# Performance work log

Hardware: AMD Instinct MI355X
Metric: run time of the kernel (lower is better)

## Reference

```python
import math
import jax, jax.numpy as jnp
from jax import lax

D_MODEL = 1024
BATCH = 16
SEQ = 256
DEPTH = 2
DEC_BATCH = 4
DEC_SEQ = 2048
PAST_LEN = 256

GRID_W = 64
HEAD_DIM = 64
GQA_Q_HEADS = 8
GQA_KV_HEADS = 2
MLA_HEADS = 8
MLA_Q_RANK = 384
MLA_KV_RANK = 256
MLA_NOPE = 64
MLA_ROPE = 32
MLA_V = 64
HY_CH = 512
HY_ORDER = 2
HY_BANDS = 8
HY_EMB = 1 + 2 * HY_BANDS
HY_FFN = 64
HY_TARGET = 1e-2
HY_FAST_DECAY_PCT = 0.3
HY_SLOW_DECAY_PCT = 1.5
N_BRANCH = 3
BRANCH_W = 512
FFN_DIM = 2816
ROPE_THETA = 10000.0
Q_BLOCK = 128
EPS = 1e-6
MOD_CHUNKS = 6
SPLIT_SIZES = (GQA_Q_HEADS * HEAD_DIM, GQA_KV_HEADS * HEAD_DIM, GQA_KV_HEADS * HEAD_DIM,
               MLA_Q_RANK, MLA_KV_RANK, MLA_ROPE, 3 * HY_CH, N_BRANCH * D_MODEL)
IN_COLS = sum(SPLIT_SIZES)


def _split_points():
    pts, acc = [], 0
    for s in SPLIT_SIZES[:-1]:
        acc += s
        pts.append(acc)
    return pts


def rms_norm(x, g):
    xf = x.astype(jnp.float32)
    y = xf * lax.rsqrt(jnp.mean(xf * xf, axis=-1, keepdims=True) + EPS)
    return (y * g.astype(jnp.float32)).astype(x.dtype)


def grid_rope(L, rot_dim):
    rows = L // GRID_W
    row = jnp.repeat(jnp.arange(rows, dtype=jnp.float32), GRID_W)
    col = jnp.tile(jnp.arange(GRID_W, dtype=jnp.float32), rows)
    axis_dim = rot_dim // 2
    inv = ROPE_THETA ** (-jnp.arange(0, axis_dim, 2, dtype=jnp.float32) / axis_dim)
    ang = jnp.concatenate([row[:, None] * inv, col[:, None] * inv], axis=-1)
    return jnp.cos(ang), jnp.sin(ang)


def apply_rope(x, rope):
    cos, sin = rope
    shp = x.shape
    xr = x.astype(jnp.float32).reshape(shp[:-1] + (shp[-1] // 2, 2))
    x0, x1 = xr[..., 0], xr[..., 1]
    c = cos[:, None, :]
    s = sin[:, None, :]
    out = jnp.stack([x0 * c - x1 * s, x0 * s + x1 * c], axis=-1).reshape(shp)
    return out.astype(x.dtype)


def blocked_attention(q, k, v, scale):
    B, Lq, H, Dk = q.shape
    Hkv = k.shape[2]
    G = H // Hkv
    Dv = v.shape[-1]
    nb = Lq // Q_BLOCK
    qb = jnp.moveaxis(q.reshape(B, nb, Q_BLOCK, Hkv, G, Dk), 1, 0)

    def one_block(qblk):
        s = jnp.einsum("bqhgd,bkhd->bhgqk", qblk, k, preferred_element_type=jnp.float32) * scale
        p = jax.nn.softmax(s, axis=-1).astype(v.dtype)
        return jnp.einsum("bhgqk,bkhd->bqhgd", p, v)

    o = lax.map(one_block, qb)
    return jnp.moveaxis(o, 0, 1).reshape(B, Lq, H, Dv)


def dwconv3(x, w, b):
    xp = jnp.pad(x, ((0, 0), (1, 1), (0, 0)))
    return xp[:, :-2] * w[0] + xp[:, 1:-1] * w[1] + xp[:, 2:] * w[2] + b


def hyena_filters(L, w1, b1, w2, b2, w3, freq):
    f32 = jnp.float32
    t = jnp.arange(L, dtype=f32)
    tn = t / max(L - 1, 1)
    bands = jnp.linspace(1e-4, HY_BANDS - 1, HY_BANDS, dtype=f32)
    ang = (2.0 * math.pi / L) * t[:, None] * bands[None, :]
    z = jnp.concatenate([tn[:, None], jnp.cos(ang), -jnp.sin(ang)], axis=-1)
    freq = freq.astype(f32)
    h = jnp.sin(freq[0] * (z @ w1.astype(f32) + b1.astype(f32)))
    h = jnp.sin(freq[1] * (h @ w2.astype(f32) + b2.astype(f32)))
    h = (h @ w3.astype(f32)).reshape(L, 2, HY_ORDER, HY_CH)
    min_decay = math.log(HY_TARGET) / HY_FAST_DECAY_PCT
    max_decay = math.log(HY_TARGET) / HY_SLOW_DECAY_PCT
    deltas = jnp.abs(jnp.linspace(min_decay, max_decay, HY_CH, dtype=f32))
    window = jnp.exp(-tn[:, None] * deltas[None, :])
    h = h * window[:, None, None, :]
    fwd = h[:, 0]
    bwd = h[1:, 1]
    l1 = jnp.sum(jnp.abs(fwd), axis=0) + jnp.sum(jnp.abs(bwd), axis=0) + EPS
    fwd = fwd / l1
    bwd = bwd / l1
    kern = jnp.concatenate([fwd, jnp.zeros((1, HY_ORDER, HY_CH), f32), bwd[::-1]], axis=0)
    return jnp.fft.rfft(kern, axis=0)


def long_conv(u, kf):
    L = u.shape[1]
    uf = jnp.fft.rfft(u.astype(jnp.float32), n=2 * L, axis=1)
    return jnp.fft.irfft(uf * kf[None], n=2 * L, axis=1)[:, :L].astype(u.dtype)


def hyena_branch(hy_in, lp):
    L = hy_in.shape[1]
    u = dwconv3(hy_in, lp["hy_short_w"], lp["hy_short_b"])
    v, x1, x2 = jnp.split(u, 3, axis=-1)
    kf = hyena_filters(L, lp["hy_w1"], lp["hy_b1"], lp["hy_w2"], lp["hy_b2"], lp["hy_w3"], lp["hy_freq"])
    z = v
    for n, gate in enumerate((x1, x2)):
        z = gate * (long_conv(z, kf[:, n]) + lp["hy_bias"][n] * z)
    return z


def token_mixers(h, lp, ctx_cache, rope_a, rope_b):
    B, L, _ = h.shape
    proj = h @ lp["w_in"]
    q_a, k_a, v_a, cq, ckv, kpe, hy_in, gates = jnp.split(proj, _split_points(), axis=-1)
    q_a = rms_norm(q_a.reshape(B, L, GQA_Q_HEADS, HEAD_DIM), lp["gqa_q_norm"])
    k_a = rms_norm(k_a.reshape(B, L, GQA_KV_HEADS, HEAD_DIM), lp["gqa_k_norm"])
    v_a = v_a.reshape(B, L, GQA_KV_HEADS, HEAD_DIM)
    cq = rms_norm(cq, lp["mla_q_norm"])
    q_b = (cq @ lp["mla_w_uq"]).reshape(B, L, MLA_HEADS, MLA_NOPE + MLA_ROPE)
    q_nope, q_pe = q_b[..., :MLA_NOPE], q_b[..., MLA_NOPE:]
    ckv = rms_norm(ckv, lp["mla_kv_norm"])
    kpe = kpe[:, :, None, :]
    if ctx_cache is None:
        new_ctx = (k_a, v_a, ckv, kpe[:, :, 0])
        keys_a, vals_a, ckv_all, kpe_all = k_a, v_a, ckv, kpe
    else:
        new_ctx = None
        q_a = apply_rope(q_a, rope_a)
        q_pe = apply_rope(q_pe, rope_b)
        c_k, c_v, c_ckv, c_kpe = ctx_cache
        keys_a = jnp.concatenate([c_k, apply_rope(k_a, rope_a)], axis=1)
        vals_a = jnp.concatenate([c_v, v_a], axis=1)
        ckv_all = jnp.concatenate([c_ckv, ckv], axis=1)
        kpe_all = jnp.concatenate([c_kpe[:, :, None, :], apply_rope(kpe, rope_b)], axis=1)
    o_a = blocked_attention(q_a, keys_a, vals_a, HEAD_DIM ** -0.5).reshape(B, L, BRANCH_W)
    kv = (ckv_all @ lp["mla_w_ukv"]).reshape(B, -1, MLA_HEADS, MLA_NOPE + MLA_V)
    k_b = jnp.concatenate([kv[..., :MLA_NOPE], jnp.broadcast_to(kpe_all, kv.shape[:-1] + (MLA_ROPE,))], axis=-1)
    q_b = jnp.concatenate([q_nope, q_pe], axis=-1)
    o_b = blocked_attention(q_b, k_b, kv[..., MLA_NOPE:], (MLA_NOPE + MLA_ROPE) ** -0.5).reshape(B, L, BRANCH_W)
    o_c = hyena_branch(hy_in, lp)
    branches = jnp.einsum("nblc,ncd->nbld", jnp.stack([o_a, o_b, o_c]), lp["w_branch"])
    g = jax.nn.sigmoid(gates.reshape(B, L, N_BRANCH, D_MODEL))
    merged = jnp.einsum("blnd,nbld->bld", g, branches)
    return merged @ lp["w_out"], new_ctx


def conv_ffn(h, lp):
    u = dwconv3(h @ lp["ffn_up"], lp["ffn_conv_w"], lp["ffn_conv_b"])
    a, g = jnp.split(u, 2, axis=-1)
    return (jax.nn.silu(g) * a) @ lp["ffn_down"]


def trunk_layer(x, cond, lp, ctx_cache, rope_a, rope_b):
    mod = (jax.nn.silu(cond) @ lp["w_mod"] + lp["b_mod"])[:, None, :]
    sh1, sc1, g1, sh2, sc2, g2 = jnp.split(mod, MOD_CHUNKS, axis=-1)
    h = rms_norm(x, lp["norm1"]) * (1 + sc1) + sh1
    o, new_ctx = token_mixers(h, lp, ctx_cache, rope_a, rope_b)
    x = x + g1 * o
    h = rms_norm(x, lp["norm2"]) * (1 + sc2) + sh2
    x = x + g2 * conv_ffn(h, lp)
    return x, new_ctx


def setup_inputs(seed: int = 0) -> dict:
    key = jax.random.key(seed)
    keys = iter(jax.random.split(key, 48))
    f32 = jnp.float32
    D = D_MODEL

    def nrm(shape, scale):
        return jax.random.normal(next(keys), shape, f32) * scale

    def gain(shape):
        return 1.0 + nrm(shape, 0.05)

    return {
        "x_prompt": nrm((BATCH, SEQ, D), 1.0),
        "x_sample": nrm((DEC_BATCH, DEC_SEQ, D), 1.0),
        "cache_gqa_k": nrm((DEC_BATCH, DEPTH, PAST_LEN, GQA_KV_HEADS, HEAD_DIM), 1.0),
        "cache_gqa_v": nrm((DEC_BATCH, DEPTH, PAST_LEN, GQA_KV_HEADS, HEAD_DIM), 1.0),
        "cache_mla_ckv": nrm((DEC_BATCH, DEPTH, PAST_LEN, MLA_KV_RANK), 1.0),
        "cache_mla_kpe": nrm((DEC_BATCH, DEPTH, PAST_LEN, MLA_ROPE), 1.0),
        "c": nrm((DEC_BATCH, D), 1.0),
        "c_ctx": nrm((D,), 1.0),
        "w_mod": nrm((DEPTH, D, MOD_CHUNKS * D), 0.5 * D ** -0.5),
        "b_mod": nrm((DEPTH, MOD_CHUNKS * D), 0.01),
        "norm1": gain((DEPTH, D)),
        "norm2": gain((DEPTH, D)),
        "w_in": nrm((DEPTH, D, IN_COLS), D ** -0.5),
        "gqa_q_norm": gain((DEPTH, HEAD_DIM)),
        "gqa_k_norm": gain((DEPTH, HEAD_DIM)),
        "mla_q_norm": gain((DEPTH, MLA_Q_RANK)),
        "mla_kv_norm": gain((DEPTH, MLA_KV_RANK)),
        "mla_w_uq": nrm((DEPTH, MLA_Q_RANK, MLA_HEADS * (MLA_NOPE + MLA_ROPE)), MLA_Q_RANK ** -0.5),
        "mla_w_ukv": nrm((DEPTH, MLA_KV_RANK, MLA_HEADS * (MLA_NOPE + MLA_V)), MLA_KV_RANK ** -0.5),
        "hy_short_w": nrm((DEPTH, 3, 3 * HY_CH), 3 ** -0.5),
        "hy_short_b": nrm((DEPTH, 3 * HY_CH), 0.02),
        "hy_w1": nrm((DEPTH, HY_EMB, HY_FFN), HY_EMB ** -0.5),
        "hy_b1": nrm((DEPTH, HY_FFN), 0.1),
        "hy_w2": nrm((DEPTH, HY_FFN, HY_FFN), HY_FFN ** -0.5),
        "hy_b2": nrm((DEPTH, HY_FFN), 0.1),
        "hy_w3": nrm((DEPTH, HY_FFN, 2 * HY_ORDER * HY_CH), HY_FFN ** -0.5),
        "hy_freq": gain((DEPTH, 2, HY_FFN)),
        "hy_bias": nrm((DEPTH, HY_ORDER, HY_CH), 0.5),
        "w_branch": nrm((DEPTH, N_BRANCH, BRANCH_W, D), BRANCH_W ** -0.5),
        "w_out": nrm((DEPTH, D, D), D ** -0.5),
        "ffn_up": nrm((DEPTH, D, 2 * FFN_DIM), D ** -0.5),
        "ffn_conv_w": nrm((DEPTH, 3, 2 * FFN_DIM), 3 ** -0.5),
        "ffn_conv_b": nrm((DEPTH, 2 * FFN_DIM), 0.02),
        "ffn_down": nrm((DEPTH, FFN_DIM, D), FFN_DIM ** -0.5),
        "final_norm": gain((D,)),
    }


def reference(x_prompt, x_sample, cache_gqa_k, cache_gqa_v, cache_mla_ckv, cache_mla_kpe, c, c_ctx,
              w_mod, b_mod, norm1, norm2, w_in, gqa_q_norm, gqa_k_norm, mla_q_norm, mla_kv_norm,
              mla_w_uq, mla_w_ukv, hy_short_w, hy_short_b, hy_w1, hy_b1, hy_w2, hy_b2, hy_w3, hy_freq,
              hy_bias, w_branch, w_out, ffn_up, ffn_conv_w, ffn_conv_b, ffn_down, final_norm):
    L_lat = x_sample.shape[1]
    rope_a = grid_rope(L_lat, HEAD_DIM)
    rope_b = grid_rope(L_lat, MLA_ROPE)
    xp = x_prompt
# ... rest of the reference not shown
```

## Files before the change

### kernel.hip

```cpp
#include <hip/hip_runtime.h>
#include <hip/hip_cooperative_groups.h>
#include <cstdio>
#include <cstdint>
namespace cg = cooperative_groups;
namespace pg8 {
#define PG8_LAS __attribute__((address_space(3)))
typedef unsigned short bf16_t;
typedef short bf16x8 __attribute__((ext_vector_type(8)));
typedef float f32x4 __attribute__((ext_vector_type(4)));
typedef unsigned u32x4 __attribute__((ext_vector_type(4)));
constexpr int BM = 256, BK = 64, HALF = 128, HTB = HALF * BK * 2  , STAGE_BYTES = 8 * HTB, NXCD = 8, WGM = 8;

__host__ __device__ __forceinline__ int lds_byte(int r, int c) { const int st = (r >> 4) * 2 + (c >> 5), rr = r & 15, cc = c & 31, ob = rr * 64 + cc * 2; return st * 1024 + (ob ^ (((ob >> 9) & 1) << 5)); }
__host__ __device__ __forceinline__ void stage_rc(int b, int& R, int& C) { const int st = b / 1024, sb = b % 1024, swz = sb ^ (((sb >> 9) & 1) << 5); R = (st >> 1) * 16 + swz / 64; C = (st & 1) * 32 + (swz % 64) / 2; }
__host__ __device__ __forceinline__ int perm32(int rho) { const int n = rho >> 4, i = rho & 15; return 8 * (i >> 2) + 4 * n + (i & 3); }

struct Unit { int pm, pn; };
struct Gemm { const bf16_t* A; const bf16_t* Bt; int M, N, K, lda, ldb; };

struct StaticOrder {
    int nM, nN, nwg, G, c;
    __host__ __device__ void init(int M, int N, int G_, int c_) { nM = M / BM; nN = N / BM; nwg = nM * nN; G = G_; c = c_; }
    __host__ __device__ bool next(int i, Unit& u) const {
        const long L = (long)i * G + c; if (L >= nwg) return false;
        int wgid = (int)L; { const int q = nwg / NXCD, r = nwg % NXCD, xcd = wgid % NXCD, off = wgid / NXCD; wgid = (xcd < r ? xcd * (q + 1) : r * (q + 1) + (xcd - r) * q) + off; }
        const int nig = WGM * nN, gid = wgid / nig, fm = gid * WGM, gsz = (nM - fm) < WGM ? (nM - fm) : WGM;
        u.pm = fm + ((wgid % nig) % gsz); u.pn = (wgid % nig) / gsz; return true;
    }
    __device__ __forceinline__ void a_ready(const Unit&) const {}
    __device__ __forceinline__ void done(const Unit&) const {}
};

#ifndef GAS
#define GAS __attribute__((address_space(1)))
#endif
typedef float f32x2v __attribute__((ext_vector_type(2)));
typedef __bf16 bf16x2v __attribute__((ext_vector_type(2)));
__device__ __forceinline__ unsigned cvt_pk_bf16(float lo, float hi) { const f32x2v v = {lo, hi}; const bf16x2v b = __builtin_convertvector(v, bf16x2v); return __builtin_bit_cast(unsigned, b); }
__device__ __forceinline__ float sigm(float x) { return __builtin_amdgcn_rcpf(1.f + __expf(-x)); }
#define EPI_FOR _Pragma("unroll") for (int ai = 0; ai < 2; ++ai) _Pragma("unroll") for (int m = 0; m < 4; ++m) _Pragma("unroll") for (int bj = 0; bj < 2; ++bj)

template <int ACT  > struct EpiStore {
    static constexpr bool PERM = true, AFTER_DRAIN = false;
    bf16_t* O; int ld;
    __device__ __forceinline__ void operator()(const f32x4 (&acc)[2][2][4][2], const Unit& u, int wr, int wc, int fr, int fq) const {
        const int row0 = u.pm * BM + wr * 64 + fr, col0 = u.pn * BM + wc * 32 + 8 * fq;
        EPI_FOR { f32x4 v0 = acc[ai][bj][m][0], v1 = acc[ai][bj][m][1];
            if (ACT == 1) { v0 = (f32x4){sigm(v0[0]), sigm(v0[1]), sigm(v0[2]), sigm(v0[3])}; v1 = (f32x4){sigm(v1[0]), sigm(v1[1]), sigm(v1[2]), sigm(v1[3])}; }
            u32x4 w; w.x = cvt_pk_bf16(v0[0], v0[1]); w.y = cvt_pk_bf16(v0[2], v0[3]); w.z = cvt_pk_bf16(v1[0], v1[1]); w.w = cvt_pk_bf16(v1[2], v1[3]);
            *(GAS u32x4*)(O + (size_t)(row0 + ai * HALF + m * 16) * ld + col0 + bj * HALF) = w; }
    }
};
struct EpiSeg {
    static constexpr bool PERM = true, AFTER_DRAIN = false;
    bf16_t *QA, *KV, *CQ, *CKV, *HY;
    __device__ __forceinline__ void operator()(const f32x4 (&acc)[2][2][4][2], const Unit& u, int wr, int wc, int fr, int fq) const {
        bf16_t* base; int ld, coff; const int pn = u.pn;
        if (pn < 2) { base = QA; ld = 512; coff = 256 * pn; } else if (pn == 2) { base = KV; ld = 256; coff = 0; } else if (pn < 5) { base = CQ; ld = 512; coff = 256 * (pn - 3); }
        else if (pn == 5) { base = CKV; ld = 256; coff = 0; } else { base = HY; ld = 1536; coff = 256 * (pn - 6); }
        const int row0 = u.pm * BM + wr * 64 + fr, col0 = coff + wc * 32 + 8 * fq;
        EPI_FOR { const f32x4 v0 = acc[ai][bj][m][0], v1 = acc[ai][bj][m][1];
            u32x4 w; w.x = cvt_pk_bf16(v0[0], v0[1]); w.y = cvt_pk_bf16(v0[2], v0[3]); w.z = cvt_pk_bf16(v1[0], v1[1]); w.w = cvt_pk_bf16(v1[2], v1[3]);
            *(GAS u32x4*)(base + (size_t)(row0 + ai * HALF + m * 16) * ld + col0 + bj * HALF) = w; }
    }
};
template <int MODE  > struct EpiMerge {
    static constexpr bool PERM = true, AFTER_DRAIN = false;
    const bf16_t* S; float* Macc; bf16_t* Mbf;
    __device__ __forceinline__ void operator()(const f32x4 (&acc)[2][2][4][2], const Unit& u, int wr, int wc, int fr, int fq) const {
        const int row0 = u.pm * BM + wr * 64 + fr, col0 = u.pn * BM + wc * 32 + 8 * fq;
        EPI_FOR { const size_t off = (size_t)(row0 + ai * HALF + m * 16) * 1024 + col0 + bj * HALF;
            const u32x4 sw = *(const GAS u32x4*)(S + off);
            f32x4 s0 = (f32x4){__uint_as_float(sw.x << 16), __uint_as_float(sw.x & 0xffff0000u), __uint_as_float(sw.y << 16), __uint_as_float(sw.y & 0xffff0000u)};
            f32x4 s1 = (f32x4){__uint_as_float(sw.z << 16), __uint_as_float(sw.z & 0xffff0000u), __uint_as_float(sw.w << 16), __uint_as_float(sw.w & 0xffff0000u)};
            f32x4 v0 = acc[ai][bj][m][0] * s0, v1 = acc[ai][bj][m][1] * s1;
            if (MODE >= 1) { v0 = v0 + *(const GAS f32x4*)(Macc + off); v1 = v1 + *(const GAS f32x4*)(Macc + off + 4); }
            if (MODE <= 1) { *(GAS f32x4*)(Macc + off) = v0; *(GAS f32x4*)(Macc + off + 4) = v1; }
            else { u32x4 w; w.x = cvt_pk_bf16(v0[0], v0[1]); w.y = cvt_pk_bf16(v0[2], v0[3]); w.z = cvt_pk_bf16(v1[0], v1[1]); w.w = cvt_pk_bf16(v1[2], v1[3]); *(GAS u32x4*)(Mbf + off) = w; } }
    }
};
struct EpiResid {
    static constexpr bool PERM = true, AFTER_DRAIN = false;
    float* X; const float* gate;
    __device__ __forceinline__ void operator()(const f32x4 (&acc)[2][2][4][2], const Unit& u, int wr, int wc, int fr, int fq) const {
        const int row0 = u.pm * BM + wr * 64 + fr, col0 = u.pn * BM + wc * 32 + 8 * fq;
        const int mrow = (u.pm < 16) ? 0 : 1 + ((u.pm - 16) >> 3);
        const float* gp = gate + (size_t)mrow * 6144 + col0;
        f32x4 g[2][2];
#pragma unroll
        for (int bj = 0; bj < 2; ++bj) { g[bj][0] = *(const GAS f32x4*)(gp + bj * HALF); g[bj][1] = *(const GAS f32x4*)(gp + bj * HALF + 4); }
        EPI_FOR { float* xp = X + (size_t)(row0 + ai * HALF + m * 16) * 1024 + col0 + bj * HALF;
            const f32x4 x0 = *(const GAS f32x4*)xp, x1 = *(const GAS f32x4*)(xp + 4);
            *(GAS f32x4*)xp = x0 + g[bj][0] * acc[ai][bj][m][0]; *(GAS f32x4*)(xp + 4) = x1 + g[bj][1] * acc[ai][bj][m][1]; }
    }
};

template <class Epi, class Sched, bool ALIGN_EPI = false, bool SP2 = false>
__device__ __forceinline__ void gemm_phase(PG8_LAS unsigned char* lds, const Gemm g, const Sched& S, const Epi& E) {
    int tid_l = threadIdx.x; asm volatile("" : "+v"(tid_l));
    const int tid = tid_l, wid = __builtin_amdgcn_readfirstlane(tid >> 6), lane = tid & 63, wr = wid >> 2, wc = wid & 3, fr = lane & 15, fq = lane >> 4;
    const int K = g.K, nt = K / BK;
    unsigned voffA[2], voffB[2];
#pragma unroll
    for (int i = 0; i < 2; ++i) { int R, C; stage_rc(tid * 16 + i * 8192, R, C); const int Rb = Epi::PERM ? ((R & ~31) + perm32(R & 31)) : R;
        voffA[i] = (unsigned)(R * g.lda + C) * 2u; voffB[i] = (unsigned)(Rb * g.ldb + C) * 2u; }
    const size_t kstep = (size_t)(BK * 2);
    const size_t hstepA = (size_t)HALF * g.lda * 2, hstepB = (size_t)HALF * g.ldb * 2;
    const size_t tstepA = 2 * hstepA, tstepB = 2 * hstepB;
    const unsigned ldsw = (unsigned)wid * 1024u;
    const int aoff = lds_byte(wr * 64 + fr, fq * 8), boff = lds_byte(wc * 32 + fr, fq * 8);
#define PG8_SA(b, h) (((b) * 2 + (h)) * HTB)
#define PG8_SB(b, h) ((4 + (b) * 2 + (h)) * HTB)
#define PG8_STAGE(bufoff, gbase, voff) do { _Pragma("unroll") for (int _i = 0; _i < 2; ++_i) \
        __builtin_amdgcn_global_load_lds((const unsigned*)((const char*)(gbase) + (voff)[_i]), (PG8_LAS unsigned*)(lds + (bufoff) + ldsw + _i * 8192), 16, 0, 0); } while (0)
#define PG8_LDA(dst, b, h) do { _Pragma("unroll") for (int m = 0; m < 4; ++m) _Pragma("unroll") for (int k = 0; k < 2; ++k) dst[m][k] = *(const PG8_LAS bf16x8*)(lds + PG8_SA(b, h) + aoff + m * 2048 + k * 1024); } while (0)
#define PG8_LDB(dst, b, h) do { _Pragma("unroll") for (int n = 0; n < 2; ++n) _Pragma("unroll") for (int k = 0; k < 2; ++k) dst[n][k] = *(const PG8_LAS bf16x8*)(lds + PG8_SB(b, h) + boff + n * 2048 + k * 1024); } while (0)
#define PG8_MMA(ai, bj, At, Bt) do { __builtin_amdgcn_s_setprio(1); _Pragma("unroll") for (int m = 0; m < 4; ++m) _Pragma("unroll") for (int n = 0; n < 2; ++n) _Pragma("unroll") for (int k = 0; k < 2; ++k) \
        acc[ai][bj][m][n] = __builtin_amdgcn_mfma_f32_16x16x32_bf16(Bt[n][k], At[m][k], acc[ai][bj][m][n], 0, 0, 0); __builtin_amdgcn_s_setprio(0); } while (0)
#define PG8_WAIT_V(n) asm volatile("s_waitcnt vmcnt(" #n ")" ::: "memory")
#define PG8_WAIT_L(n) asm volatile("s_waitcnt lgkmcnt(" #n ")" ::: "memory")
#define PG8_BAR __builtin_amdgcn_s_barrier()
#define PG8_SCHED __builtin_amdgcn_sched_barrier(0)
    Unit cur, nxt; int ui = 0;
    if (!S.next(0, cur)) return;
    f32x4 acc[2][2][4][2];
#pragma unroll
    for (int a = 0; a < 2; ++a)
#pragma unroll
        for (int b = 0; b < 2; ++b)
#pragma unroll
            for (int m = 0; m < 4; ++m)
#pragma unroll
                for (int n = 0; n < 2; ++n) acc[a][b][m][n] = (f32x4){0.f, 0.f, 0.f, 0.f};
    bf16x8 At[4][2], B0[2][2], B1[2][2];
    const char* cA = (const char*)g.A + (size_t)cur.pm * tstepA; const char* cB = (const char*)g.Bt + (size_t)cur.pn * tstepB;
    S.a_ready(cur);
    if constexpr (SP2) {
        PG8_STAGE(PG8_SB(0, 0), cB, voffB); PG8_STAGE(PG8_SB(0, 1), cB + hstepB, voffB); PG8_STAGE(PG8_SA(0, 0), cA, voffA); PG8_STAGE(PG8_SA(0, 1), cA + hstepA, voffA);
        if (wr == 1) PG8_BAR;
        PG8_WAIT_V(2); PG8_BAR;
        PG8_STAGE(PG8_SB(1, 0), cB + kstep, voffB); PG8_STAGE(PG8_SA(1, 0), cA + kstep, voffA); PG8_STAGE(PG8_SB(1, 1), cB + hstepB + kstep, voffB);
        PG8_WAIT_V(6); PG8_BAR;
    } else {
        PG8_STAGE(PG8_SB(0, 0), cB, voffB); PG8_STAGE(PG8_SA(0, 0), cA, voffA); PG8_STAGE(PG8_SB(0, 1), cB + hstepB, voffB); PG8_STAGE(PG8_SA(0, 1), cA + hstepA, voffA);
        if (wr == 1) PG8_BAR;
        PG8_WAIT_V(4); PG8_BAR;
        PG8_STAGE(PG8_SB(1, 0), cB + kstep, voffB); PG8_STAGE(PG8_SA(1, 0), cA + kstep, voffA); PG8_STAGE(PG8_SB(1, 1), cB + hstepB + kstep, voffB);
        PG8_WAIT_V(6); PG8_BAR;
    }
    for (;;) {
        const bool has_next = S.next(ui + 1, nxt);
        const char* nA = has_next ? (const char*)g.A + (size_t)nxt.pm * tstepA : cA; const char* nB = has_next ? (const char*)g.Bt + (size_t)nxt.pn * tstepB : cB;
        for (int t = 0; t < nt; t += 2) {
            const bool last = (t == nt - 2);
            const char* a1 = cA + (size_t)(t + 1) * kstep;
            const char* a2 = last ? nA : cA + (size_t)(t + 2) * kstep; const char* b2 = last ? nB : cB + (size_t)(t + 2) * kstep;
            const char* a3 = a2 + kstep; const char* b3 = b2 + kstep;
            if (last && has_next) S.a_ready(nxt);
            if constexpr (SP2) {
            PG8_LDB(B0, 0, 0); PG8_LDB(B1, 0, 1); PG8_SCHED; PG8_LDA(At, 0, 0); PG8_STAGE(PG8_SA(1, 1), a1 + hstepA, voffA);
            PG8_WAIT_V(8); PG8_WAIT_L(0); PG8_BAR; PG8_MMA(0, 0, At, B0); PG8_MMA(0, 1, At, B1); PG8_BAR; PG8_SCHED;
            PG8_LDA(At, 0, 1); PG8_STAGE(PG8_SB(0, 0), b2, voffB); PG8_STAGE(PG8_SB(0, 1), b2 + hstepB, voffB); PG8_STAGE(PG8_SA(0, 0), a2, voffA);
            PG8_WAIT_V(8); PG8_WAIT_L(0); PG8_BAR; PG8_MMA(1, 0, At, B0); PG8_MMA(1, 1, At, B1); PG8_BAR; PG8_SCHED;
            PG8_LDB(B0, 1, 0); PG8_LDB(B1, 1, 1); PG8_SCHED; PG8_LDA(At, 1, 0); PG8_STAGE(PG8_SA(0, 1), a2 + hstepA, voffA);
            PG8_WAIT_V(8); PG8_WAIT_L(0); PG8_BAR; PG8_MMA(0, 0, At, B0); PG8_MMA(0, 1, At, B1); PG8_BAR; PG8_SCHED;
            PG8_LDA(At, 1, 1); PG8_STAGE(PG8_SB(1, 0), b3, voffB); PG8_STAGE(PG8_SB(1, 1), b3 + hstepB, voffB); PG8_STAGE(PG8_SA(1, 0), a3, voffA);
            PG8_WAIT_V(8); PG8_WAIT_L(0); PG8_BAR; PG8_MMA(1, 0, At, B0); PG8_MMA(1, 1, At, B1); PG8_BAR; PG8_SCHED;
            } else {
            PG8_LDB(B0, 0, 0); PG8_SCHED; PG8_LDA(At, 0, 0); PG8_STAGE(PG8_SA(1, 1), a1 + hstepA, voffA);
            PG8_WAIT_L(8); PG8_BAR; PG8_WAIT_L(0); PG8_MMA(0, 0, At, B0); PG8_BAR; PG8_SCHED;
            PG8_LDB(B1, 0, 1); PG8_STAGE(PG8_SB(0, 0), b2, voffB);
            PG8_BAR; PG8_WAIT_L(0); PG8_MMA(0, 1, At, B1); PG8_BAR;
            PG8_LDA(At, 0, 1); PG8_STAGE(PG8_SA(0, 0), a2, voffA);
            PG8_BAR; PG8_WAIT_L(0); PG8_MMA(1, 0, At, B0); PG8_BAR; PG8_SCHED;
            PG8_STAGE(PG8_SB(0, 1), b2 + hstepB, voffB);
            PG8_WAIT_V(6); PG8_BAR; PG8_MMA(1, 1, At, B1); PG8_BAR;
            PG8_LDB(B0, 1, 0); PG8_SCHED; PG8_LDA(At, 1, 0); PG8_STAGE(PG8_SA(0, 1), a2 + hstepA, voffA);
            PG8_WAIT_L(8); PG8_BAR; PG8_WAIT_L(0); PG8_MMA(0, 0, At, B0); PG8_BAR; PG8_SCHED;
            PG8_LDB(B1, 1, 1); PG8_STAGE(PG8_SB(1, 0), b3, voffB);
            PG8_BAR; PG8_WAIT_L(0); PG8_MMA(0, 1, At, B1); PG8_BAR;
            PG8_LDA(At, 1, 1); PG8_STAGE(PG8_SA(1, 0), a3, voffA);
            PG8_BAR; PG8_WAIT_L(0); PG8_MMA(1, 0, At, B0); PG8_BAR; PG8_SCHED;
            PG8_STAGE(PG8_SB(1, 1), b3 + hstepB, voffB);
            PG8_WAIT_V(6); PG8_BAR; PG8_MMA(1, 1, At, B1); PG8_BAR;
            }
        }
        if constexpr (ALIGN_EPI) { if (wr == 0) PG8_BAR; }
        if constexpr (!Epi::AFTER_DRAIN) { E(acc, cur, wr, wc, fr, fq); S.done(cur); }
        if (!has_next) break;
#pragma unroll
        for (int a = 0; a < 2; ++a)
#pragma unroll
            for (int b = 0; b < 2; ++b)
#pragma unroll
                for (int m = 0; m < 4; ++m)
#pragma unroll
                    for (int n = 0; n < 2; ++n) acc[a][b][m][n] = (f32x4){0.f, 0.f, 0.f, 0.f};
        cur = nxt; cA = nA; cB = nB; ++ui;
        if constexpr (ALIGN_EPI) { if (wr == 1) PG8_BAR; }
    }
    PG8_WAIT_V(0);
    if constexpr (!ALIGN_EPI) { if (wr == 0) PG8_BAR; }
    PG8_BAR;
    if constexpr (Epi::AFTER_DRAIN) { E.fused(acc, cur, wr, wc, fr, fq, lds, wid, lane); S.done(cur); }
#undef PG8_SA
#undef PG8_SB
#undef PG8_STAGE
#undef PG8_LDA
#undef PG8_LDB
#undef PG8_MMA
#undef PG8_WAIT_V
#undef PG8_WAIT_L
#undef PG8_BAR
#undef PG8_SCHED
}
}

constexpr int TCTX = 4096, TLAT = 8192, TT = 12288, DM = 1024, NKEYROWS = 13312;
constexpr float EPSN = 1e-6f;
constexpr size_t MiB = 1u << 20;
constexpr size_t WS_MOD = 0, MOD_BYTES = 2 * 5 * 6144 * 4, WS_BAR = 262144, BAR_REGION = 16384, ZERO_BYTES = WS_BAR + 5 * BAR_REGION;
constexpr size_t WS_HID = 1 * MiB;
constexpr size_t WS_WIN = 3 * MiB, WS_WG = 9 * MiB, WS_WUQ = 15 * MiB, WS_WKN = 16 * MiB, WS_WVV = 16 * MiB + 262144, WS_WB = 17 * MiB, WS_WO = 20 * MiB, WS_WUP = 22 * MiB, WS_WDN = 33 * MiB;
constexpr size_t WS_U = 39 * MiB, WS_ACT = 171 * MiB, WS_HBF = 171 * MiB;
constexpr size_t WS_QA = 39 * MiB, WS_KVR = 51 * MiB, WS_CQ = 57 * MiB, WS_CKVR = 69 * MiB, WS_HYR = 75 * MiB, WS_OA = 75 * MiB, WS_OB = 87 * MiB, WS_OC = 99 * MiB;
constexpr size_t WS_UT = 111 * MiB, WS_QB = 147 * MiB, WS_CKVALL = 195 * MiB, WS_KPEALL = 202 * MiB, WS_KNB = 203 * MiB, WS_VTB = 216 * MiB, WS_KA = 229 * MiB, WS_VTA = 233 * MiB;
constexpr size_t WS_S = 111 * MiB, WS_MBF = 135 * MiB, WS_MACC = 195 * MiB, WS_END = 256 * MiB;
constexpr int KA_LAT = 16 * 2 * 256 * 64;
constexpr int UT_LAT = 16 * 1536 * 256;
constexpr int OUT_K = 12582912, OUT_V = 13631488, OUT_CKV = 14680064, OUT_KPE = 16777216;
constexpr int LDS_BYTES = 147456;
constexpr int NPHASE = 24;

#ifndef GAS
#define GAS __attribute__((address_space(1)))
#endif
#define LAS __attribute__((address_space(3)))
typedef unsigned short bf16;
typedef unsigned v4u __attribute__((ext_vector_type(4)));
typedef unsigned v2u __attribute__((ext_vector_type(2)));
typedef float f32x4 __attribute__((ext_vector_type(4)));
typedef float f32x16 __attribute__((ext_vector_type(16)));
typedef short bf16x8 __attribute__((ext_vector_type(8)));
typedef short bf16x4 __attribute__((ext_vector_type(4)));
#define LDS_WAIT() asm volatile("s_waitcnt lgkmcnt(0)" ::: "memory")
__device__ __forceinline__ unsigned f2bf(float f) { unsigned u = __builtin_bit_cast(unsigned, f); return (u + 0x7fffu + ((u >> 16) & 1u)) >> 16; }
__device__ __forceinline__ unsigned pk2(float lo, float hi) { return f2bf(lo) | (f2bf(hi) << 16); }
__device__ __forceinline__ float bflo(unsigned w) { return __uint_as_float(w << 16); }
__device__ __forceinline__ float bfhi(unsigned w) { return __uint_as_float(w & 0xffff0000u); }
__device__ __forceinline__ float bf1(bf16 b) { return __uint_as_float(((unsigned)b) << 16); }
__device__ __forceinline__ void fsincos(float x, float& s, float& c) { float rev = x * 0.15915494309189535f; rev = rev - rintf(rev); s = __builtin_amdgcn_sinf(rev); c = __builtin_amdgcn_cosf(rev); }
__device__ __forceinline__ float fsin(float x) { float rev = x * 0.15915494309189535f; rev = rev - rintf(rev); return __builtin_amdgcn_sinf(rev); }
__device__ __forceinline__ float wave_sum(float v) {
#pragma unroll
    for (int o = 1; o < 64; o <<= 1) v += __shfl_xor(v, o);
    return v;
}
__device__ __forceinline__ void rope2(float& x0, float& x1, float ang) { float s, c; fsincos(ang, s, c); const float a = x0 * c - x1 * s, b = x0 * s + x1 * c; x0 = a; x1 = b; }
#define L2_10000 13.287712379549449f

__device__ __forceinline__ void transpose_item(const float* W, size_t ldw, int k0, int n0, bf16* WT, size_t ldt, int drow0, LAS float* scr, int lane) {
    float wv[32];
#pragma unroll
    for (int i = 0; i < 32; ++i) wv[i] = ((const GAS float*)W)[(size_t)(k0 + 2 * i + (lane >> 5)) * ldw + n0 + (lane & 31)];
#pragma unroll
    for (int i = 0; i < 32; ++i) scr[(2 * i + (lane >> 5)) * 33 + (lane & 31)] = wv[i];
    LDS_WAIT(); asm volatile("" ::: "memory");
    const int c = lane & 7;
#pragma unroll
    for (int j = 0; j < 4; ++j) { const int n = (lane >> 3) + 8 * j; const LAS float* s = scr + (8 * c) * 33 + n;
        v4u o; o.x = pk2(s[0 * 33], s[1 * 33]); o.y = pk2(s[2 * 33], s[3 * 33]); o.z = pk2(s[4 * 33], s[5 * 33]); o.w = pk2(s[6 * 33], s[7 * 33]);
        *(GAS v4u*)(WT + (size_t)(drow0 + n) * ldt + k0 + 8 * c) = o; }
    LDS_WAIT(); asm volatile("" ::: "memory");
}

#define XB_TMO      128
#define XB_XCNT(j)  (256  + 64 * (j))
#define XB_XSUB(j)  (1280 + 64 * (j))
#define XB_XGEN(j)  (2304 + 64 * (j))
#define XB_TOP      3328
#define XB_TOPGEN   3392
#define XCD_BAR_WORDS 3456
#define XB_SPIN_CAP (1u << 18)

__device__ __forceinline__ unsigned xb_ld(unsigned* p)              { return __hip_atomic_load(p, __ATOMIC_RELAXED, __HIP_MEMORY_SCOPE_AGENT); }
__device__ __forceinline__ unsigned xb_add(unsigned* p, unsigned v) { return __hip_atomic_fetch_add(p, v, __ATOMIC_RELAXED, __HIP_MEMORY_SCOPE_AGENT); }
__device__ __forceinline__ unsigned xb_xcc_id() { return (unsigned)__builtin_amdgcn_s_getreg((3 << 11) | 20) & 0xFu; }
#define XB_SPIN(cond, bar) do { unsigned _sp = 0; while (cond) { __builtin_amdgcn_s_sleep(1); \
    if ((++_sp & 255u) == 0u) { if (xb_ld(&(bar)[XB_TMO])) break; if (_sp > XB_SPIN_CAP) { atomicAdd(&(bar)[XB_TMO], 1u); break; } } } } while (0)

struct XcdBarrier {
    unsigned* bar; unsigned x;
    volatile LAS unsigned* st;
};

__device__ __forceinline__ XcdBarrier xcd_barrier_post(unsigned* bar, volatile LAS unsigned* st) {
    XcdBarrier b; b.bar = bar; b.x = xb_xcc_id(); b.st = st;
    if (threadIdx.x == 0) (void)xb_add(&bar[XB_XCNT(b.x)], 1u);
    return b;
}
__device__ __forceinline__ void xcd_barrier_complete(unsigned* bar, unsigned x, unsigned& nloc, unsigned& nx) {
    const unsigned G = gridDim.x * gridDim.y * gridDim.z;
    unsigned sum, cnt, mine, sp = 0u;
    for (;;) {
        sum = 0u; cnt = 0u; mine = 0u;
#pragma unroll
        for (unsigned j = 0; j < 16; ++j) { const unsigned c = xb_ld(&bar[XB_XCNT(j)]); sum += c; cnt += (c > 0u) ? 1u : 0u; mine = (j == x) ? c : mine; }
        if (sum == G) break;
        __builtin_amdgcn_s_sleep(1);
        if ((++sp & 255u) == 0u) { if (xb_ld(&bar[XB_TMO])) break; if (sp > XB_SPIN_CAP) { atomicAdd(&bar[XB_TMO], 1u); break; } }
// ... 452 lines not shown
                for (int k = 0; k < 4; ++k) OC[(size_t)(rowbase + 32 * ca + 8 * g4 + 4 * h + k) * 512 + c] = (bf16)f2bf(z[4 * g4 + k]);
        }
    }
    __syncthreads();
}
#ifndef PHMASK
#define PHMASK 0x1fff
#endif
#define PH_ON(k) (((PHMASK) >> (k)) & 1)
#define L1_INV() do { asm volatile("s_waitcnt vmcnt(0)" ::: "memory"); __builtin_amdgcn_fence(__ATOMIC_ACQUIRE, "agent"); asm volatile("s_waitcnt vmcnt(0)" ::: "memory"); __syncthreads(); } while (0)
template <class T> __device__ __forceinline__ T* asglobal(T* p) { return (T*)(GAS T*)p; }
__global__ void __launch_bounds__(512, 2) mega_fwd(Args a) {
    extern __shared__ __attribute__((aligned(16))) unsigned char lds_raw[];
    LAS unsigned char* lds = (LAS unsigned char*)lds_raw;
    cg::grid_group grid = cg::this_grid();
    const int bid = blockIdx.x;
    using pg8::Gemm; using pg8::StaticOrder;
    const int ph_lo = a.ph_lo, ph_hi = a.ph_hi;
    volatile LAS unsigned* MISC = (volatile LAS unsigned*)(lds + LDS_BYTES - 64);
    if (threadIdx.x < 16) MISC[threadIdx.x] = 0u;
    __syncthreads();
    if (ph_hi > NPHASE) { __syncthreads(); grid.sync(); }
    XcdBarrier bar = xcd_barrier_post((unsigned*)(a.ws + WS_BAR + (size_t)a.li * BAR_REGION), MISC);
#pragma unroll 1
    for (int ph = ph_lo; ph < ph_hi; ++ph) {
        int tid = threadIdx.x; asm volatile("" : "+v"(tid));
        int G = gridDim.x; asm volatile("" : "+s"(G)); const int NGW = G * 8, NGT = G * 512;
        unsigned char* ws = a.ws; asm volatile("" : "+s"(ws));
#if defined(__HIP_DEVICE_COMPILE__)
#define ASSUME_GLOBAL(p) __builtin_assume(!__builtin_amdgcn_is_shared((const void*)(p)) && !__builtin_amdgcn_is_private((const void*)(p)))
#else
#define ASSUME_GLOBAL(p) ((void)0)
#endif
        ASSUME_GLOBAL(ws); ASSUME_GLOBAL(a.ws); ASSUME_GLOBAL(a.out);
#pragma unroll
        for (int i = 0; i < 35; ++i) ASSUME_GLOBAL(a.in[i]);
        const int lane = tid & 63, wave = __builtin_amdgcn_readfirstlane(tid >> 6), gw = bid * 8 + wave, gt = bid * 512 + tid;
        const int l = (ph >= 1 && ph < 23) ? (ph - 1) / 11 : 0, sub = (ph >= 1 && ph < 23) ? (ph - 1) % 11 : -1;
        float* mod = (float*)(ws + WS_MOD) + (size_t)l * 5 * 6144;
        if (PH_ON(11) && ph == 0) { p0_mod_hid(a, lds, bid, G, tid, gw, NGW, lane); wconv_phase(a, 0, lds, gw, NGW, gt, NGT, wave, lane); }
        else if (PH_ON(12) && ph == 23) { norm_phase(a, 0, 2, false, gw, NGW, lane); }
        else if (PH_ON(0) && sub == 0) { if (l == 1) wconv_phase(a, 1, lds, gw, NGW, gt, NGT, wave, lane); norm_phase(a, l, 0, l == 0, gw, NGW, lane); }
        else if (PH_ON(1) && sub == 1) {
            Gemm g{(const bf16*)(ws + WS_HBF), (const bf16*)(ws + WS_WIN), TT, 3072, 1024, 1024, 1024}; StaticOrder S; S.init(TT, 3072, G, bid);
            pg8::EpiSeg E{(bf16*)(ws + WS_QA), (bf16*)(ws + WS_KVR), (bf16*)(ws + WS_CQ), (bf16*)(ws + WS_CKVR), (bf16*)(ws + WS_HYR)};
            pg8::gemm_phase<pg8::EpiSeg, StaticOrder, true, true>(lds, g, S, E);
        }
        else if (PH_ON(2) && sub == 2) { post_phase(a, l, lds, bid, G, tid, gw, NGW, gt, NGT, lane); }
        else if (PH_ON(3) && sub == 3) {
#pragma unroll 1
            for (int q = 0; q < 3; ++q) {
                Gemm g; StaticOrder S; pg8::EpiStore<0> E;
                if (q == 0) { g = Gemm{(const bf16*)(ws + WS_CQ), (const bf16*)(ws + WS_WUQ), TT, 768, 384, 512, 384}; S.init(TT, 768, G, bid); E = pg8::EpiStore<0>{(bf16*)(ws + WS_QB), 768}; }
                else if (q == 1) { g = Gemm{(const bf16*)(ws + WS_CKVALL), (const bf16*)(ws + WS_WKN), NKEYROWS, 512, 256, 256, 256}; S.init(NKEYROWS, 512, G, (bid + G - 144 % G) % G); E = pg8::EpiStore<0>{(bf16*)(ws + WS_KNB), 512}; }
                else { g = Gemm{(const bf16*)(ws + WS_WVV), (const bf16*)(ws + WS_CKVALL), 512, NKEYROWS, 256, 256, 256}; S.init(512, NKEYROWS, G, (bid + G - 248 % G) % G); E = pg8::EpiStore<0>{(bf16*)(ws + WS_VTB), NKEYROWS}; }
                pg8::gemm_phase<pg8::EpiStore<0>, StaticOrder, true, true>(lds, g, S, E);
            }
        }
        else if (PH_ON(4) && sub == 4) {
            const bf16 *QA = (const bf16*)(ws + WS_QA), *QB = (const bf16*)(ws + WS_QB), *KA = (const bf16*)(ws + WS_KA), *VTA = (const bf16*)(ws + WS_VTA);
            const bf16 *KNB = (const bf16*)(ws + WS_KNB), *VTB = (const bf16*)(ws + WS_VTB), *KPE = (const bf16*)(ws + WS_KPEALL);
            bf16 *OA = (bf16*)(ws + WS_OA), *OB = (bf16*)(ws + WS_OB);
            const float slA = 0.125f * 1.4426950408889634f, slB = 0.10206207261596575f * 1.4426950408889634f;
            const int sel = a.pad;
            for (int it = bid; it < 1792; it += G) {
                { const bool is_hy = (it >= 512 && it < 1024) || it >= 1280; if ((sel == 1 && is_hy) || (sel == 2 && !is_hy)) continue; }
                if (it < 256 || (it >= 1024 && it < 1152)) {
                    const bool lat = it < 256; const int u = lat ? (G == 256 ? ((bid & 7) * 4 + (bid >> 6)) * 8 + ((bid >> 3) & 7) : it) : it - 1024;
                    const int b = lat ? u >> 6 : u >> 3, hh = lat ? (u >> 3) & 7 : u & 7, qb = lat ? u & 7 : 0;
                    const int row0 = lat ? TCTX + b * 2048 + qb * 256 : b * 256, key0 = lat ? TCTX + b * 2304 : b * 256;
                    attn_unit<96>(lds, tid, QB + (size_t)row0 * 768 + hh * 96, 768, KNB + (size_t)key0 * 512 + hh * 64, 512, KPE + (size_t)key0 * 32, VTB + (size_t)(hh * 64) * NKEYROWS + key0, NKEYROWS,
                                  lat ? 2304 : 256, OB + (size_t)row0 * 512 + hh * 64, 512, slB, lat, qb * 256);
                } else if (it < 512 || (it >= 1152 && it < 1280)) {
                    const bool lat = it < 512; const int u = lat ? (G == 256 ? ((bid & 7) * 4 + (bid >> 6)) * 8 + ((bid >> 3) & 7) : it - 256) : it - 1152;
                    const int b = lat ? u >> 6 : u >> 3, hh = lat ? (u >> 3) & 7 : u & 7, qb = lat ? u & 7 : 0, kvh = hh >> 2;
                    const int row0 = lat ? TCTX + b * 2048 + qb * 256 : b * 256, nk = lat ? 2304 : 256;
                    const size_t kbase = lat ? (size_t)KA_LAT + (size_t)(b * 2 + kvh) * 2304 * 64 : (size_t)(b * 2 + kvh) * 256 * 64;
                    attn_unit<64>(lds, tid, QA + (size_t)row0 * 512 + hh * 64, 512, KA + kbase, 64, nullptr, VTA + kbase, nk, nk, OA + (size_t)row0 * 512 + hh * 64, 512, slA, false, 0);
                } else if (it < 1024) { hyena_unit<true>(a, l, it - 512, lds, tid); }
                else { hyena_unit<false>(a, l, it - 1280, lds, tid); }
            }
        }
        else if (PH_ON(5) && sub == 5) {
            const bf16* HBF = (const bf16*)(ws + WS_HBF); bf16* Sg = (bf16*)(ws + WS_S); float* MACC = (float*)(ws + WS_MACC); bf16* MBF = (bf16*)(ws + WS_MBF);
#pragma unroll 1
            for (int n = 0; n < 3; ++n) {
                { Gemm g{HBF, (const bf16*)(ws + WS_WG) + (size_t)n * 1024 * 1024, TT, 1024, 1024, 1024, 1024}; StaticOrder S; S.init(TT, 1024, G, bid);
                  pg8::EpiStore<1> E{Sg, 1024}; pg8::gemm_phase<pg8::EpiStore<1>, StaticOrder, true, true>(lds, g, S, E); }
                Gemm g{(const bf16*)(ws + WS_OA) + (size_t)n * TT * 512, (const bf16*)(ws + WS_WB) + (size_t)n * 1024 * 512, TT, 1024, 512, 512, 512}; StaticOrder S; S.init(TT, 1024, G, bid);
                if (n == 0) { pg8::EpiMerge<0> E{Sg, MACC, MBF}; pg8::gemm_phase<pg8::EpiMerge<0>, StaticOrder, true, true>(lds, g, S, E); }
                else if (n == 1) { pg8::EpiMerge<1> E{Sg, MACC, MBF}; pg8::gemm_phase<pg8::EpiMerge<1>, StaticOrder, true, true>(lds, g, S, E); }
                else { pg8::EpiMerge<2> E{Sg, MACC, MBF}; pg8::gemm_phase<pg8::EpiMerge<2>, StaticOrder, true, true>(lds, g, S, E); }
            }
        }
        else if (PH_ON(6) && sub == 6) {
            Gemm g{(const bf16*)(ws + WS_MBF), (const bf16*)(ws + WS_WO), TT, 1024, 1024, 1024, 1024}; StaticOrder S; S.init(TT, 1024, G, bid);
            pg8::EpiResid E{a.out, mod + 2048}; pg8::gemm_phase<pg8::EpiResid, StaticOrder, true, true>(lds, g, S, E);
        }
        else if (PH_ON(7) && sub == 7) { norm_phase(a, l, 1, false, gw, NGW, lane); }
        else if (PH_ON(8) && sub == 8) {
            Gemm g{(const bf16*)(ws + WS_HBF), (const bf16*)(ws + WS_WUP), TT, 5632, 1024, 1024, 1024}; StaticOrder S; S.init(TT, 5632, G, bid);
            pg8::EpiStore<0> E{(bf16*)(ws + WS_U), 5632}; pg8::gemm_phase<pg8::EpiStore<0>, StaticOrder, true, true>(lds, g, S, E);
        }
        else if (PH_ON(9) && sub == 9) { ffnconv_phase(a, l, gt, NGT); }
        else if (PH_ON(10) && sub == 10) {
            Gemm g{(const bf16*)(ws + WS_ACT), (const bf16*)(ws + WS_WDN), TT, 1024, 2816, 2816, 2816}; StaticOrder S; S.init(TT, 1024, G, bid);
            pg8::EpiResid E{a.out, mod + 5120}; pg8::gemm_phase<pg8::EpiResid, StaticOrder, true, true>(lds, g, S, E);
        }
#ifdef EXTRA_SYNCS
        for (int q = 0; q < EXTRA_SYNCS; ++q) { __syncthreads(); grid.sync(); }
#endif
        if (ph + 1 < ph_hi) xcd_barrier(bar);
    }
}

extern "C" void kernel_launch(void* const* d_in, const int* in_sizes, int n_in, void* d_out, int out_size, void* d_ws, size_t ws_size, hipStream_t stream) {
    static int grid = 0;
    if (grid == 0) {
        if (n_in != 35 || ws_size < WS_END) { fprintf(stderr, "kernel_launch: unexpected n_in %d / ws %zu\n", n_in, ws_size); grid = -1; return; }
        int dev = 0, cus = 0, per_cu = 0;
        if (hipGetDevice(&dev) != hipSuccess || hipDeviceGetAttribute(&cus, hipDeviceAttributeMultiprocessorCount, dev) != hipSuccess) { grid = -1; return; }
        if (hipFuncSetAttribute((const void*)mega_fwd, hipFuncAttributeMaxDynamicSharedMemorySize, LDS_BYTES) != hipSuccess) { fprintf(stderr, "kernel_launch: hipFuncSetAttribute failed\n"); grid = -1; return; }
        if (hipOccupancyMaxActiveBlocksPerMultiprocessor(&per_cu, (const void*)mega_fwd, 512, LDS_BYTES) != hipSuccess || per_cu < 1) { fprintf(stderr, "kernel_launch: occupancy query says %d\n", per_cu); per_cu = 1; }
        (void)hipGetLastError();
        grid = cus;
    }
    if (grid < 0) return;
    if (hipMemsetAsync((char*)d_ws + WS_MOD, 0, ZERO_BYTES, stream) != hipSuccess) { fprintf(stderr, "kernel_launch: memset failed\n"); return; }
    Args a{};
    for (int i = 0; i < 35; ++i) a.in[i] = (const float*)d_in[i];
    a.out = (float*)d_out; a.ws = (unsigned char*)d_ws;
#if defined(MK_PER_PHASE)
    for (int p = 0; p < NPHASE; ++p) { a.ph_lo = p; a.ph_hi = p + 1; a.li = 0; void* args[] = {&a};
        hipError_t e = hipLaunchCooperativeKernel((const void*)mega_fwd, dim3(grid), dim3(512), args, LDS_BYTES, stream);
        if (e != hipSuccess) { fprintf(stderr, "launch %d failed: %s\n", p, hipGetErrorString(e)); break; } }
#else
#if defined(PROBE_SUB)
#ifndef PROBE_SEL
#define PROBE_SEL 0
#endif
    { const int k0 = 1 + PROBE_SUB, k1 = 12 + PROBE_SUB; const int cuts[6][2] = {{0, k0 + 1}, {k0, k0 + 1}, {k0 + 1, k1 + 1}, {k1, k1 + 1}, {k1 + 1, NPHASE}, {0, 0}};
      for (int c = 0; c < 5; ++c) { a.ph_lo = cuts[c][0]; a.ph_hi = cuts[c][1]; a.li = c; a.pad = (c == 1 || c == 3) ? PROBE_SEL : 0; if (a.ph_lo >= a.ph_hi) continue; void* args[] = {&a};
          hipError_t e = hipLaunchCooperativeKernel((const void*)mega_fwd, dim3(grid), dim3(512), args, LDS_BYTES, stream);
          if (e != hipSuccess) { fprintf(stderr, "cooperative launch failed: %s\n", hipGetErrorString(e)); break; } } }
#elif defined(PROBE_CUTS)
    { const int k0 = 1 + PROBE_CUTS, k1 = 12 + PROBE_CUTS; const int cuts[4][2] = {{0, k0 + 1}, {k0 + 1, k1 + 1}, {k1 + 1, NPHASE}, {0, 0}};
      for (int c = 0; c < 3; ++c) { a.ph_lo = cuts[c][0]; a.ph_hi = cuts[c][1]; a.li = c; if (a.ph_lo >= a.ph_hi) continue; void* args[] = {&a};
          hipError_t e = hipLaunchCooperativeKernel((const void*)mega_fwd, dim3(grid), dim3(512), args, LDS_BYTES, stream);
          if (e != hipSuccess) { fprintf(stderr, "cooperative launch failed: %s\n", hipGetErrorString(e)); break; } } }
#else
    a.ph_lo = 0; a.ph_hi = NPHASE; void* args[] = {&a};
    hipError_t e = hipLaunchCooperativeKernel((const void*)mega_fwd, dim3(grid), dim3(512), args, LDS_BYTES, stream);
    if (e != hipSuccess) fprintf(stderr, "cooperative launch failed: %s (grid %d)\n", hipGetErrorString(e), grid);
#endif
#endif
}
```

Before: 2.138 ms.

## Batch three gate GEMMs into one wide GEMM and accumulate merge in bf16

Phase 5 now computes the three sigmoid gate projections as a single N=3072 GEMM writing to three separate gate buffers, then runs the three branch-projection GEMMs. Before, it ran three separate N=1024 gate GEMMs interleaved with the branch GEMMs. The gate buffers are spread across the workspace with an xcd barrier in between. The merge accumulator changes from an fp32 buffer to a bf16 buffer that is read and written in place, which halves accumulator traffic. In exchange, the partial sums are rounded to bf16 twice more, and a wider GEMM gives better tile utilisation at the cost of one extra barrier and more workspace.

```diff
diff --git a/kernel.hip b/kernel.hip
--- a/kernel.hip
+++ b/kernel.hip
@@ -64,9 +64,21 @@
             *(GAS u32x4*)(base + (size_t)(row0 + ai * HALF + m * 16) * ld + col0 + bj * HALF) = w; }
     }
 };
-template <int MODE  > struct EpiMerge {
+struct EpiGate {
     static constexpr bool PERM = true, AFTER_DRAIN = false;
-    const bf16_t* S; float* Macc; bf16_t* Mbf;
+    bf16_t* S0;
+    __device__ __forceinline__ void operator()(const f32x4 (&acc)[2][2][4][2], const Unit& u, int wr, int wc, int fr, int fq) const {
+        const int n = u.pn >> 2; bf16_t* base = (bf16_t*)((unsigned char*)S0 + (size_t)n * (72u << 20) - (size_t)(n >> 1) * (48u << 20));
+        const int row0 = u.pm * BM + wr * 64 + fr, col0 = (u.pn & 3) * BM + wc * 32 + 8 * fq;
+        EPI_FOR { f32x4 v0 = acc[ai][bj][m][0], v1 = acc[ai][bj][m][1];
+            v0 = (f32x4){sigm(v0[0]), sigm(v0[1]), sigm(v0[2]), sigm(v0[3])}; v1 = (f32x4){sigm(v1[0]), sigm(v1[1]), sigm(v1[2]), sigm(v1[3])};
+            u32x4 w; w.x = cvt_pk_bf16(v0[0], v0[1]); w.y = cvt_pk_bf16(v0[2], v0[3]); w.z = cvt_pk_bf16(v1[0], v1[1]); w.w = cvt_pk_bf16(v1[2], v1[3]);
+            *(GAS u32x4*)(base + (size_t)(row0 + ai * HALF + m * 16) * 1024 + col0 + bj * HALF) = w; }
+    }
+};
+struct EpiMerge {
+    static constexpr bool PERM = true, AFTER_DRAIN = false;
+    const bf16_t* S; bf16_t* M; int MODE;
     __device__ __forceinline__ void operator()(const f32x4 (&acc)[2][2][4][2], const Unit& u, int wr, int wc, int fr, int fq) const {
         const int row0 = u.pm * BM + wr * 64 + fr, col0 = u.pn * BM + wc * 32 + 8 * fq;
         EPI_FOR { const size_t off = (size_t)(row0 + ai * HALF + m * 16) * 1024 + col0 + bj * HALF;
@@ -74,9 +86,10 @@
             f32x4 s0 = (f32x4){__uint_as_float(sw.x << 16), __uint_as_float(sw.x & 0xffff0000u), __uint_as_float(sw.y << 16), __uint_as_float(sw.y & 0xffff0000u)};
             f32x4 s1 = (f32x4){__uint_as_float(sw.z << 16), __uint_as_float(sw.z & 0xffff0000u), __uint_as_float(sw.w << 16), __uint_as_float(sw.w & 0xffff0000u)};
             f32x4 v0 = acc[ai][bj][m][0] * s0, v1 = acc[ai][bj][m][1] * s1;
-            if (MODE >= 1) { v0 = v0 + *(const GAS f32x4*)(Macc + off); v1 = v1 + *(const GAS f32x4*)(Macc + off + 4); }
-            if (MODE <= 1) { *(GAS f32x4*)(Macc + off) = v0; *(GAS f32x4*)(Macc + off + 4) = v1; }
-            else { u32x4 w; w.x = cvt_pk_bf16(v0[0], v0[1]); w.y = cvt_pk_bf16(v0[2], v0[3]); w.z = cvt_pk_bf16(v1[0], v1[1]); w.w = cvt_pk_bf16(v1[2], v1[3]); *(GAS u32x4*)(Mbf + off) = w; } }
+            if (MODE >= 1) { const u32x4 mw = *(const GAS u32x4*)(M + off);
+                v0 = v0 + (f32x4){__uint_as_float(mw.x << 16), __uint_as_float(mw.x & 0xffff0000u), __uint_as_float(mw.y << 16), __uint_as_float(mw.y & 0xffff0000u)};
+                v1 = v1 + (f32x4){__uint_as_float(mw.z << 16), __uint_as_float(mw.z & 0xffff0000u), __uint_as_float(mw.w << 16), __uint_as_float(mw.w & 0xffff0000u)}; }
+            u32x4 w; w.x = cvt_pk_bf16(v0[0], v0[1]); w.y = cvt_pk_bf16(v0[2], v0[3]); w.z = cvt_pk_bf16(v1[0], v1[1]); w.w = cvt_pk_bf16(v1[2], v1[3]); *(GAS u32x4*)(M + off) = w; }
     }
 };
 struct EpiResid {
@@ -225,7 +238,7 @@
 constexpr size_t WS_U = 39 * MiB, WS_ACT = 171 * MiB, WS_HBF = 171 * MiB;
 constexpr size_t WS_QA = 39 * MiB, WS_KVR = 51 * MiB, WS_CQ = 57 * MiB, WS_CKVR = 69 * MiB, WS_HYR = 75 * MiB, WS_OA = 75 * MiB, WS_OB = 87 * MiB, WS_OC = 99 * MiB;
 constexpr size_t WS_UT = 111 * MiB, WS_QB = 147 * MiB, WS_CKVALL = 195 * MiB, WS_KPEALL = 202 * MiB, WS_KNB = 203 * MiB, WS_VTB = 216 * MiB, WS_KA = 229 * MiB, WS_VTA = 233 * MiB;
-constexpr size_t WS_S = 111 * MiB, WS_MBF = 135 * MiB, WS_MACC = 195 * MiB, WS_END = 256 * MiB;
+constexpr size_t WS_S0 = 39 * MiB, WS_S1 = 111 * MiB, WS_S2 = 135 * MiB, WS_MBF = 195 * MiB, WS_END = 256 * MiB;
 constexpr int KA_LAT = 16 * 2 * 256 * 64;
 constexpr int UT_LAT = 16 * 1536 * 256;
 constexpr int OUT_K = 12582912, OUT_V = 13631488, OUT_CKV = 14680064, OUT_KPE = 16777216;
@@ -844,15 +857,15 @@
             }
         }
         else if (PH_ON(5) && sub == 5) {
-            const bf16* HBF = (const bf16*)(ws + WS_HBF); bf16* Sg = (bf16*)(ws + WS_S); float* MACC = (float*)(ws + WS_MACC); bf16* MBF = (bf16*)(ws + WS_MBF);
+            static_assert(WS_S1 == WS_S0 + 72 * MiB && WS_S2 == WS_S0 + 96 * MiB, "gate buffer arithmetic");
+            bf16 *S0 = (bf16*)(ws + WS_S0), *MBF = (bf16*)(ws + WS_MBF);
+            { Gemm g{(const bf16*)(ws + WS_HBF), (const bf16*)(ws + WS_WG), TT, 3072, 1024, 1024, 1024}; StaticOrder S; S.init(TT, 3072, G, bid);
+              pg8::EpiGate E{S0}; pg8::gemm_phase<pg8::EpiGate, StaticOrder, true, true>(lds, g, S, E); }
+            xcd_barrier(bar);
 #pragma unroll 1
             for (int n = 0; n < 3; ++n) {
-                { Gemm g{HBF, (const bf16*)(ws + WS_WG) + (size_t)n * 1024 * 1024, TT, 1024, 1024, 1024, 1024}; StaticOrder S; S.init(TT, 1024, G, bid);
-                  pg8::EpiStore<1> E{Sg, 1024}; pg8::gemm_phase<pg8::EpiStore<1>, StaticOrder, true, true>(lds, g, S, E); }
                 Gemm g{(const bf16*)(ws + WS_OA) + (size_t)n * TT * 512, (const bf16*)(ws + WS_WB) + (size_t)n * 1024 * 512, TT, 1024, 512, 512, 512}; StaticOrder S; S.init(TT, 1024, G, bid);
-                if (n == 0) { pg8::EpiMerge<0> E{Sg, MACC, MBF}; pg8::gemm_phase<pg8::EpiMerge<0>, StaticOrder, true, true>(lds, g, S, E); }
-                else if (n == 1) { pg8::EpiMerge<1> E{Sg, MACC, MBF}; pg8::gemm_phase<pg8::EpiMerge<1>, StaticOrder, true, true>(lds, g, S, E); }
-                else { pg8::EpiMerge<2> E{Sg, MACC, MBF}; pg8::gemm_phase<pg8::EpiMerge<2>, StaticOrder, true, true>(lds, g, S, E); }
+                pg8::EpiMerge E{(const bf16*)(ws + WS_S0 + (size_t)n * (72u << 20) - (size_t)(n >> 1) * (48u << 20)), MBF, n}; pg8::gemm_phase<pg8::EpiMerge, StaticOrder, true, true>(lds, g, S, E);
             }
         }
         else if (PH_ON(6) && sub == 6) {
```

Result: no change. 2.114 ms (-1.1%).
